# Performance work log

Measured on AMD Instinct MI355X. Metric: run time of the kernel, lower is better.

## Reference

```python
import jax, jax.numpy as jnp
from jax import lax
import numpy as np


D_MODEL = 1024
BATCH = 8
SEQ = 2048
DEPTH = 4
DEC_BATCH = 128
DEC_SEQ = 4

HEAD_DIM = 64
MIX_WIDTH = D_MODEL
H_A = MIX_WIDTH // 256
H_B = MIX_WIDTH // 128
KV_HEADS = 2
GQA_GROUP = H_B // KV_HEADS
H_C = MIX_WIDTH // 256
W_A = H_A * HEAD_DIM
W_B = H_B * HEAD_DIM
W_KV = KV_HEADS * HEAD_DIM
W_C = H_C * HEAD_DIM
CHUNK = 128
WINDOW = 128
CONV_W = 3
D_FF = ((8 * D_MODEL) // 3 + 255) // 256 * 256
EPS = 1e-6
NEG = -1e30
SCALE = HEAD_DIM ** -0.5
PROJ_SIZES = [W_A, W_A, W_B, W_KV, W_KV, W_C, W_C, W_C]
IN_WIDTH = sum(PROJ_SIZES)
PROJ_SPLITS = np.cumsum(PROJ_SIZES)[:-1].tolist()


def rms_norm(x, g):
    xf = x.astype(jnp.float32)
    y = xf * lax.rsqrt(jnp.mean(xf * xf, axis=-1, keepdims=True) + EPS)
    return (y * g.astype(jnp.float32)).astype(x.dtype)


def head_layer_norm(v, g):
    vf = v.astype(jnp.float32)
    mu = jnp.mean(vf, axis=-1, keepdims=True)
    var = jnp.mean(jnp.square(vf - mu), axis=-1, keepdims=True)
    return ((vf - mu) * lax.rsqrt(var + EPS) * g.astype(jnp.float32)).astype(v.dtype)


def swiglu(x, w_gu, w_down):
    gate, up = jnp.split(x @ w_gu, 2, axis=-1)
    return (jax.nn.silu(gate) * up) @ w_down


def half_ffn(x, g_pre, g_post, w_gu, w_down):
    return x + 0.5 * rms_norm(swiglu(rms_norm(x, g_pre), w_gu, w_down), g_post)


def alibi_slopes():
    return jnp.asarray(2.0 ** (-8.0 * np.arange(1, H_B + 1) / H_B), dtype=jnp.float32)


def sink_softmax(scores, sink):
    sink = sink.astype(jnp.float32)
    m = jnp.maximum(jnp.max(scores, axis=-1, keepdims=True), sink)
    p = jnp.exp(scores - m)
    return p / (jnp.sum(p, axis=-1, keepdims=True) + jnp.exp(sink - m))


def chunk_mlp(ua, va, w_sgu, b_sgu, g_sgu):
    B, S, _ = ua.shape
    L = min(S, CHUNK)
    n = S // L
    u = jax.nn.gelu(ua, approximate=False).reshape(B, n, L, H_A, HEAD_DIM)
    v = head_layer_norm(jax.nn.gelu(va, approximate=False).reshape(B, S, H_A, HEAD_DIM),
                        g_sgu.reshape(H_A, HEAD_DIM))
    w = jnp.where(jnp.tril(jnp.ones((L, L), dtype=bool)), w_sgu[:, :L, :L], 0)
    mix = jnp.einsum('hts,bnshd->bnthd', w, v.reshape(B, n, L, H_A, HEAD_DIM))
    mix = mix + b_sgu[:, :L].T[None, None, :, :, None]
    return (u * mix).reshape(B, S, W_A), v


def swa_prompt(q, k, v, sinks, slopes):
    B, S = q.shape[:2]
    nb = S // WINDOW
    qb = q.reshape(B, nb, WINDOW, KV_HEADS, GQA_GROUP, HEAD_DIM)

    def band(t):
        tb = t.reshape(B, nb, WINDOW, KV_HEADS, HEAD_DIM)
        prev = jnp.pad(tb[:, :-1], ((0, 0), (1, 0), (0, 0), (0, 0), (0, 0)))
        return jnp.concatenate([prev, tb], axis=2)

    kb, vb = band(k), band(v)
    kpos = jnp.arange(2 * WINDOW)
    dist = (WINDOW + jnp.arange(WINDOW))[:, None] - kpos[None, :]
    valid = ((dist >= 0) & (dist < WINDOW))[None] & \
        ((jnp.arange(nb) > 0)[:, None, None] | (kpos >= WINDOW)[None, None, :])
    scores = jnp.einsum('bnqkgd,bnskd->bnkgqs', qb, kb,
                        preferred_element_type=jnp.float32) * SCALE
    scores = scores - slopes.reshape(KV_HEADS, GQA_GROUP)[:, :, None, None] * dist.astype(jnp.float32)
    scores = jnp.where(valid[None, :, None, None], scores, NEG)
    probs = sink_softmax(scores, sinks.reshape(KV_HEADS, GQA_GROUP)[:, :, None, None])
    out = jnp.einsum('bnkgqs,bnskd->bnqkgd', probs.astype(vb.dtype), vb)
    return out.reshape(B, S, W_B)


def swa_sample(q, k, v, k_buf, v_buf, sinks, slopes):
    Bd, T = q.shape[:2]
    k_all = jnp.concatenate([k_buf, k], axis=1)
    v_all = jnp.concatenate([v_buf, v], axis=1)
    dist = (WINDOW + jnp.arange(T))[:, None] - jnp.arange(WINDOW + T)[None, :]
    valid = (dist >= 0) & (dist < WINDOW)
    scores = jnp.einsum('btkgd,bskd->bkgts', q, k_all,
                        preferred_element_type=jnp.float32) * SCALE
    scores = scores - slopes.reshape(KV_HEADS, GQA_GROUP)[:, :, None, None] * dist.astype(jnp.float32)
    scores = jnp.where(valid[None, None, None], scores, NEG)
    probs = sink_softmax(scores, sinks.reshape(KV_HEADS, GQA_GROUP)[:, :, None, None])
    out = jnp.einsum('bkgts,bskd->btkgd', probs.astype(v_all.dtype), v_all)
    return out.reshape(Bd, T, W_B), k_all[:, T:], v_all[:, T:]


def short_conv(zp, w_conv, T):
    y = zp[:, 0:T] * w_conv[0]
    for j in range(1, CONV_W):
        y = y + zp[:, j:j + T] * w_conv[j]
    return y


def merge_groups(ya, yb, yc, g_out, w_out):
    ga, gb, gc = jnp.split(g_out, [W_A, W_A + W_B])
    y = jnp.concatenate([rms_norm(ya, ga), rms_norm(yb, gb), rms_norm(yc, gc)], axis=-1)
    return y @ w_out


def mixer_prompt(h, w_in, w_out, g_out, w_sgu, b_sgu, g_sgu, sinks, w_conv, slopes):
    B, S, _ = h.shape
    ua, va, q, k, v, gb, gc, hc = jnp.split(h @ w_in, PROJ_SPLITS, axis=-1)
    ya, _ = chunk_mlp(ua, va, w_sgu, b_sgu, g_sgu)
    k = k.reshape(B, S, KV_HEADS, HEAD_DIM)
    v = v.reshape(B, S, KV_HEADS, HEAD_DIM)
    yb = swa_prompt(q.reshape(B, S, KV_HEADS, GQA_GROUP, HEAD_DIM), k, v, sinks, slopes)
    z = gc * hc
    zp = jnp.pad(z, ((0, 0), (CONV_W - 1, 0), (0, 0)))
    yc = gb * short_conv(zp, w_conv, S)
    y = merge_groups(ya, yb, yc, g_out, w_out)
    return y, k[:, S - WINDOW:], v[:, S - WINDOW:], z[:, S - (CONV_W - 1):]


def mixer_sample(h, k_buf, v_buf, conv_buf, w_in, w_out, g_out, w_sgu, b_sgu, g_sgu, sinks, w_conv, slopes):
    Bd, T, _ = h.shape
    ua, va, q, k, v, gb, gc, hc = jnp.split(h @ w_in, PROJ_SPLITS, axis=-1)
    ya, v_sgu = chunk_mlp(ua, va, w_sgu, b_sgu, g_sgu)
    yb, k_new, v_new = swa_sample(q.reshape(Bd, T, KV_HEADS, GQA_GROUP, HEAD_DIM),
                                  k.reshape(Bd, T, KV_HEADS, HEAD_DIM),
                                  v.reshape(Bd, T, KV_HEADS, HEAD_DIM),
                                  k_buf, v_buf, sinks, slopes)
    z = gc * hc
    zp = jnp.concatenate([conv_buf, z], axis=1)
    yc = gb * short_conv(zp, w_conv, T)
    y = merge_groups(ya, yb, yc, g_out, w_out)
    return y, v_sgu, k_new, v_new, zp[:, T:]


def setup_inputs(seed: int = 0) -> dict:
    key = jax.random.key(seed)
    ks = jax.random.split(key, 16)
    f32 = jnp.float32

    def nrm(k, shape, s):
        return jax.random.normal(k, shape, f32) * s

    return {
        "x_prompt": nrm(ks[0], (BATCH, SEQ, D_MODEL), 1.0),
        "x_sample": nrm(ks[1], (DEC_BATCH, DEC_SEQ, D_MODEL), 1.0),
        "cache_swa_k": nrm(ks[2], (DEPTH, DEC_BATCH, WINDOW, KV_HEADS, HEAD_DIM), 1.0),
        "cache_swa_v": nrm(ks[3], (DEPTH, DEC_BATCH, WINDOW, KV_HEADS, HEAD_DIM), 1.0),
        "cache_conv": nrm(ks[4], (DEPTH, DEC_BATCH, CONV_W - 1, W_C), 1.0),
        "norm_g": 1.0 + nrm(ks[5], (DEPTH, 6, D_MODEL), 0.05),
        "w_ffn_gu": nrm(ks[6], (DEPTH, 2, D_MODEL, 2 * D_FF), D_MODEL ** -0.5),
        "w_ffn_down": nrm(ks[7], (DEPTH, 2, D_FF, D_MODEL), D_FF ** -0.5),
        "w_mix_in": nrm(ks[8], (DEPTH, D_MODEL, IN_WIDTH), D_MODEL ** -0.5),
        "w_mix_out": nrm(ks[9], (DEPTH, MIX_WIDTH, D_MODEL), MIX_WIDTH ** -0.5),
        "g_mix_out": 1.0 + nrm(ks[10], (DEPTH, MIX_WIDTH), 0.05),
        "w_sgu": nrm(ks[11], (DEPTH, H_A, CHUNK, CHUNK), CHUNK ** -0.5),
        "b_sgu": 1.0 + nrm(ks[12], (DEPTH, H_A, CHUNK), 0.1),
        "g_sgu": 1.0 + nrm(ks[13], (DEPTH, W_A), 0.05),
        "attn_sinks": nrm(ks[14], (DEPTH, H_B), 1.0),
        "w_conv": nrm(ks[15], (DEPTH, CONV_W, W_C), CONV_W ** -0.5),
    }


def reference(x_prompt, x_sample, cache_swa_k, cache_swa_v, cache_conv, norm_g, w_ffn_gu, w_ffn_down,
              w_mix_in, w_mix_out, g_mix_out, w_sgu, b_sgu, g_sgu, attn_sinks, w_conv):
    slopes = alibi_slopes()
    xp, xs = x_prompt, x_sample
    sgu_s, kp_l, vp_l, ks_l, vs_l, cp_l, cs_l = [], [], [], [], [], [], []
    for l in range(DEPTH):
        g = norm_g[l]
        xp = half_ffn(xp, g[0], g[1], w_ffn_gu[l, 0], w_ffn_down[l, 0])
        xs = half_ffn(xs, g[0], g[1], w_ffn_gu[l, 0], w_ffn_down[l, 0])
        mp, kp, vp, cp = mixer_prompt(rms_norm(xp, g[2]), w_mix_in[l], w_mix_out[l], g_mix_out[l],
                                      w_sgu[l], b_sgu[l], g_sgu[l], attn_sinks[l], w_conv[l], slopes)
        xp = xp + rms_norm(mp, g[3])
        ms, vsg, kn, vn, cn = mixer_sample(rms_norm(xs, g[2]), cache_swa_k[l], cache_swa_v[l], cache_conv[l],
                                           w_mix_in[l], w_mix_out[l], g_mix_out[l], w_sgu[l], b_sgu[l],
                                           g_sgu[l], attn_sinks[l], w_conv[l], slopes)
        xs = xs + rms_norm(ms, g[3])
        xp = half_ffn(xp, g[4], g[5], w_ffn_gu[l, 1], w_ffn_down[l, 1])
        xs = half_ffn(xs, g[4], g[5], w_ffn_gu[l, 1], w_ffn_down[l, 1])
        sgu_s.append(vsg)
        kp_l.append(kp)
        vp_l.append(vp)
        ks_l.append(kn)
        vs_l.append(vn)
        cp_l.append(cp)
        cs_l.append(cn)
    return (xp, xs, jnp.stack(sgu_s), jnp.stack(kp_l), jnp.stack(vp_l), jnp.stack(ks_l),
            jnp.stack(vs_l), jnp.stack(cp_l), jnp.stack(cs_l))
```

## Files before the change

kernel.hip:

```cpp
#include <hip/hip_runtime.h>
#include <hip/hip_cooperative_groups.h>
#include <cstdio>
namespace cg = cooperative_groups;

#define LAS __attribute__((address_space(3)))
typedef unsigned short bf16_t;
typedef short bf16x8 __attribute__((ext_vector_type(8)));
typedef short s16x4 __attribute__((ext_vector_type(4)));
typedef float f32x2 __attribute__((ext_vector_type(2)));
typedef float f32x4 __attribute__((ext_vector_type(4)));
typedef float f32x16 __attribute__((ext_vector_type(16)));
typedef unsigned u32x2 __attribute__((ext_vector_type(2)));
typedef unsigned u32x4 __attribute__((ext_vector_type(4)));
typedef __bf16 bf16v2 __attribute__((ext_vector_type(2)));

constexpr int TP = 16384, TS = 512, T = TP + TS, DM = 1024, FF = 2816, NGU = 2 * FF, NIN = 2048, PW = 1792, DEPTH = 4;
constexpr float EPS = 1e-6f;
constexpr float NEGF = -1e30f;
constexpr float LOG2E = 1.4426950408889634f;
constexpr int PC_U = 0, PC_V = 256, PC_Q = 512, PC_K = 1024, PC_VV = 1152, PC_GB = 1280, PC_Z = 1536;
constexpr size_t O_SGUV = 17301504, O_KP = 17825792, O_VP = 18350080, O_KS = 18874368, O_VS = 27262976, O_CP = 35651584, O_CS = 35667968;
constexpr size_t WS_XB = 0;
constexpr size_t WS_RS = WS_XB + (size_t)T * DM * 2;
constexpr size_t WS_ACT = WS_RS + (size_t)T * 16;
// ... 152 lines not shown
#pragma unroll
        for (int ai = 0; ai < 2; ++ai)
#pragma unroll
            for (int m = 0; m < 4; ++m) { float* rowp = C + (size_t)(row0 + ai * HALF + m * 16) * ldc + col0;
#pragma unroll
                for (int bj = 0; bj < 2; ++bj)
#pragma unroll
                    for (int n = 0; n < 2; ++n) *(f32x4*)(rowp + bj * HALF + n * 16) = acc[ai][bj][m][n]; }
    }
};
struct EpiSwiglu {
    static constexpr bool PERM = true, AFTER_DRAIN = false;
    bf16_t* O; const float* rs;
    __device__ __forceinline__ void operator()(const f32x4 (&acc)[2][2][4][2], const Unit& u, int wr, int wc, int fr, int fq) const {
        const int row0 = u.pm * BM + wr * 64 + fr, col0 = u.pn * HALF + wc * 32 + 8 * fq;
#pragma unroll
        for (int ai = 0; ai < 2; ++ai)
#pragma unroll
            for (int m = 0; m < 4; ++m) { const int row = row0 + ai * HALF + m * 16; const float s = rs_of(rs, row);
                const float c1 = -s * LOG2E, s2 = s * s; u32x4 w;
#pragma unroll
                for (int n = 0; n < 2; ++n)
#pragma unroll
                    for (int jp = 0; jp < 2; ++jp) { const f32x2 g = {acc[ai][0][m][n][2 * jp], acc[ai][0][m][n][2 * jp + 1]}, up = {acc[ai][1][m][n][2 * jp], acc[ai][1][m][n][2 * jp + 1]};
                        const f32x2 t = g * c1; f32x2 e; e.x = __builtin_amdgcn_exp2f(t.x); e.y = __builtin_amdgcn_exp2f(t.y);
                        const f32x2 d = e + 1.0f; f32x2 r; r.x = __builtin_amdgcn_rcpf(d.x); r.y = __builtin_amdgcn_rcpf(d.y);
                        const f32x2 o = (g * up) * (r * s2);
                        w[2 * n + jp] = pk2(o.x, o.y); }
                *(u32x4*)(O + (size_t)row * FF + col0) = w; }
    }
};
struct EpiMixIn {
    static constexpr bool PERM = true, AFTER_DRAIN = false;
    bf16_t* P; const float* rs;
    __device__ __forceinline__ void operator()(const f32x4 (&acc)[2][2][4][2], const Unit& u, int wr, int wc, int fr, int fq) const {
        const int row0 = u.pm * BM + wr * 64 + fr, pn = u.pn;
        if (pn >= 6) {
            const int col0 = PC_Z + HALF * (pn - 6) + wc * 32 + 8 * fq;
#pragma unroll
            for (int ai = 0; ai < 2; ++ai)
#pragma unroll
                for (int m = 0; m < 4; ++m) { const int row = row0 + ai * HALF + m * 16; const float s = rs_of(rs, row), s2 = s * s;
                    const f32x4 v0 = acc[ai][0][m][0] * acc[ai][1][m][0] * s2, v1 = acc[ai][0][m][1] * acc[ai][1][m][1] * s2;
                    u32x4 w; w.x = pk2(v0[0], v0[1]); w.y = pk2(v0[2], v0[3]); w.z = pk2(v1[0], v1[1]); w.w = pk2(v1[2], v1[3]);
                    *(u32x4*)(P + (size_t)row * PW + col0) = w; }
        } else {
            const int col0 = BM * pn + wc * 32 + 8 * fq;
#pragma unroll
            for (int ai = 0; ai < 2; ++ai)
#pragma unroll
                for (int m = 0; m < 4; ++m) { const int row = row0 + ai * HALF + m * 16; const float s = rs_of(rs, row);
#pragma unroll
                    for (int bj = 0; bj < 2; ++bj) { f32x4 v0 = acc[ai][bj][m][0] * s, v1 = acc[ai][bj][m][1] * s;
                        if (pn < 2) { v0 = gelu4(v0); v1 = gelu4(v1); }
                        u32x4 w; w.x = pk2(v0[0], v0[1]); w.y = pk2(v0[2], v0[3]); w.z = pk2(v1[0], v1[1]); w.w = pk2(v1[2], v1[3]);
                        *(u32x4*)(P + (size_t)row * PW + col0 + bj * HALF) = w; } }
        }
    }
};


struct EpiResNorm {
    static constexpr bool PERM = true, AFTER_DRAIN = true;
    float* Xf; bf16_t* XB; float* PS1; float* PS2; unsigned* cnt; const float* g; float coef; unsigned target;
    __device__ __forceinline__ void fused(const f32x4 (&acc)[2][2][4][2], const Unit& u, int wr, int wc, int fr, int fq, LAS unsigned char* lds, int wid, int lane) const {
        LAS float* tab = (LAS float*)lds;
        LAS float* scl = tab + 1024;
        const int tid = wid * 64 + lane;
#pragma unroll
        for (int ai = 0; ai < 2; ++ai)
#pragma unroll
            for (int m = 0; m < 4; ++m) { float p = 0.f;
#pragma unroll
                for (int bj = 0; bj < 2; ++bj)
#pragma unroll
                    for (int n = 0; n < 2; ++n) { const f32x4 v = acc[ai][bj][m][n]; p += (v[0] * v[0] + v[1] * v[1]) + (v[2] * v[2] + v[3] * v[3]); }
                p += __shfl_xor(p, 16); p += __shfl_xor(p, 32);
                if (fq == 0) tab[(ai * HALF + wr * 64 + m * 16 + fr) * 4 + wc] = p; }
        __syncthreads();
        if (tid < 256) { const f32x4 t4 = *(const LAS f32x4*)(tab + tid * 4);
            __hip_atomic_store(PS1 + (size_t)u.pn * TP + (u.pm * BM + tid), (t4[0] + t4[1]) + (t4[2] + t4[3]), __ATOMIC_RELAXED, __HIP_MEMORY_SCOPE_AGENT); }
        asm volatile("s_waitcnt vmcnt(0)" ::: "memory");
        __syncthreads();
        if (tid == 0) { unsigned* c = cnt + CW_CNT(u.pm);
            __hip_atomic_fetch_add(c, 1u, __ATOMIC_RELAXED, __HIP_MEMORY_SCOPE_AGENT);
            unsigned sp = 0; while (__hip_atomic_load(c, __ATOMIC_RELAXED, __HIP_MEMORY_SCOPE_AGENT) < target) { __builtin_amdgcn_s_sleep(1); if (++sp > (1u << 24)) break; }
            asm volatile("s_waitcnt vmcnt(0)" ::: "memory"); }
        __syncthreads();
        if (tid < 256) { const float* p = PS1 + (u.pm * BM + tid); float t = 0.f;
#pragma unroll
            for (int k = 0; k < 4; ++k) t += __hip_atomic_load(p + (size_t)k * TP, __ATOMIC_RELAXED, __HIP_MEMORY_SCOPE_AGENT);
            scl[tid] = fast_rsqrt(t * (1.f / DM) + EPS) * coef; }
        __syncthreads();
        const int col0 = u.pn * BM + wc * 32 + 8 * fq;
        f32x4 gv[2][2];
#pragma unroll
        for (int bj = 0; bj < 2; ++bj)
#pragma unroll
            for (int n = 0; n < 2; ++n) gv[bj][n] = *(const f32x4*)(g + col0 + bj * HALF + 4 * n);
        u32x4 xw[2][4][2];
#pragma unroll
        for (int ai = 0; ai < 2; ++ai)
#pragma unroll
            for (int m = 0; m < 4; ++m)
#pragma unroll
                for (int bj = 0; bj < 2; ++bj) xw[ai][m][bj] = *(const u32x4*)(XB + ((size_t)u.pm * BM + ai * HALF + wr * 64 + m * 16 + fr) * DM + col0 + bj * HALF);
#pragma unroll
        for (int ai = 0; ai < 2; ++ai)
#pragma unroll
            for (int m = 0; m < 4; ++m) { const int lrow = ai * HALF + wr * 64 + m * 16 + fr; const size_t row = (size_t)u.pm * BM + lrow; const float sc = scl[lrow]; float p2 = 0.f;
#pragma unroll
                for (int bj = 0; bj < 2; ++bj) { const u32x4 w = xw[ai][m][bj];
                    f32x4 x0 = {bflo(w.x), bfhi(w.x), bflo(w.y), bfhi(w.y)}, x1 = {bflo(w.z), bfhi(w.z), bflo(w.w), bfhi(w.w)};
                    x0 = x0 + acc[ai][bj][m][0] * gv[bj][0] * sc; x1 = x1 + acc[ai][bj][m][1] * gv[bj][1] * sc;
                    p2 += ((x0[0] * x0[0] + x0[1] * x0[1]) + (x0[2] * x0[2] + x0[3] * x0[3])) + ((x1[0] * x1[0] + x1[1] * x1[1]) + (x1[2] * x1[2] + x1[3] * x1[3]));
                    u32x4 o; o.x = pk2(x0[0], x0[1]); o.y = pk2(x0[2], x0[3]); o.z = pk2(x1[0], x1[1]); o.w = pk2(x1[2], x1[3]);
                    *(u32x4*)(XB + row * DM + col0 + bj * HALF) = o;
                    if (Xf) { *(f32x4*)(Xf + row * DM + col0 + bj * HALF) = x0; *(f32x4*)(Xf + row * DM + col0 + bj * HALF + 4) = x1; } }
                p2 += __shfl_xor(p2, 16); p2 += __shfl_xor(p2, 32);
                if (fq == 0) tab[lrow * 4 + wc] = p2; }
        __syncthreads();
        if (tid < 256) { const f32x4 t4 = *(const LAS f32x4*)(tab + tid * 4); PS2[(size_t)(u.pm * BM + tid) * 4 + u.pn] = (t4[0] + t4[1]) + (t4[2] + t4[3]); }
        __syncthreads();
    }
};

template <class Epi, bool ALIGN_EPI = false, bool SP2 = false>
__device__ __forceinline__ void gemm_phase(LAS unsigned char* lds, const Gemm g, const StaticOrder& S, const Epi& E) {
    const int tid = opaque_tid(), wid = __builtin_amdgcn_readfirstlane(tid >> 6), lane = tid & 63, wr = wid >> 2, wc = wid & 3, fr = lane & 15, fq = lane >> 4;
    const int K = g.K, nt = K / BK;
    unsigned voffA[2], voffB[2];
#pragma unroll
    for (int i = 0; i < 2; ++i) { int R, C; stage_rc(tid * 16 + i * 8192, R, C); const int Rb = Epi::PERM ? ((R & ~31) + perm32(R & 31)) : R;
        voffA[i] = (unsigned)(R * K + C) * 2u; voffB[i] = (unsigned)(Rb * K + C) * 2u; }
    const size_t kstep = (size_t)(BK * 2);
    const size_t hstep = (size_t)HALF * K * 2;
    const size_t tstep = 2 * hstep;
    const unsigned ldsw = (unsigned)wid * 1024u;
    const int aoff = lds_byte(wr * 64 + fr, fq * 8), boff = lds_byte(wc * 32 + fr, fq * 8);
#define PG8_SA(b, h) (((b) * 2 + (h)) * HTB)
#define PG8_SB(b, h) ((4 + (b) * 2 + (h)) * HTB)
#define PG8_STAGE(bufoff, gbase, voff) do { _Pragma("unroll") for (int _i = 0; _i < 2; ++_i) \
        __builtin_amdgcn_global_load_lds((const unsigned*)((const char*)(gbase) + (voff)[_i]), (LAS unsigned*)(lds + (bufoff) + ldsw + _i * 8192), 16, 0, 0); } while (0)
#define PG8_LDA(dst, b, h) do { _Pragma("unroll") for (int m = 0; m < 4; ++m) _Pragma("unroll") for (int k = 0; k < 2; ++k) dst[m][k] = *(const LAS bf16x8*)(lds + PG8_SA(b, h) + aoff + m * 2048 + k * 1024); } while (0)
#define PG8_LDB(dst, b, h) do { _Pragma("unroll") for (int n = 0; n < 2; ++n) _Pragma("unroll") for (int k = 0; k < 2; ++k) dst[n][k] = *(const LAS bf16x8*)(lds + PG8_SB(b, h) + boff + n * 2048 + k * 1024); } while (0)
#define PG8_MMA(ai, bj, At, Bt) do { __builtin_amdgcn_s_setprio(1); _Pragma("unroll") for (int m = 0; m < 4; ++m) _Pragma("unroll") for (int n = 0; n < 2; ++n) _Pragma("unroll") for (int k = 0; k < 2; ++k) \
        acc[ai][bj][m][n] = __builtin_amdgcn_mfma_f32_16x16x32_bf16(Bt[n][k], At[m][k], acc[ai][bj][m][n], 0, 0, 0); __builtin_amdgcn_s_setprio(0); } while (0)
#define PG8_WAIT_V(n) asm volatile("s_waitcnt vmcnt(" #n ")" ::: "memory")
#define PG8_WAIT_L(n) asm volatile("s_waitcnt lgkmcnt(" #n ")" ::: "memory")
#define PG8_BAR __builtin_amdgcn_s_barrier()
#define PG8_SCHED __builtin_amdgcn_sched_barrier(0)
    Unit cur, nxt; int ui = 0;
    if (!S.next(0, cur)) return;
    f32x4 acc[2][2][4][2];
#pragma unroll
    for (int a = 0; a < 2; ++a)
#pragma unroll
        for (int b = 0; b < 2; ++b)
#pragma unroll
            for (int m = 0; m < 4; ++m)
#pragma unroll
                for (int n = 0; n < 2; ++n) acc[a][b][m][n] = (f32x4){0.f, 0.f, 0.f, 0.f};
    bf16x8 At[4][2], B0[2][2], B1[2][2];
    const char* cA = (const char*)g.A + (size_t)cur.pm * tstep; const char* cB = (const char*)g.Bt + (size_t)cur.pn * tstep;
    if constexpr (SP2) {
        PG8_STAGE(PG8_SB(0, 0), cB, voffB); PG8_STAGE(PG8_SB(0, 1), cB + hstep, voffB); PG8_STAGE(PG8_SA(0, 0), cA, voffA); PG8_STAGE(PG8_SA(0, 1), cA + hstep, voffA);
        if (wr == 1) PG8_BAR;
        PG8_WAIT_V(2); PG8_BAR;
        PG8_STAGE(PG8_SB(1, 0), cB + kstep, voffB); PG8_STAGE(PG8_SA(1, 0), cA + kstep, voffA); PG8_STAGE(PG8_SB(1, 1), cB + hstep + kstep, voffB);
        PG8_WAIT_V(6); PG8_BAR;
    } else {
        PG8_STAGE(PG8_SB(0, 0), cB, voffB); PG8_STAGE(PG8_SA(0, 0), cA, voffA); PG8_STAGE(PG8_SB(0, 1), cB + hstep, voffB); PG8_STAGE(PG8_SA(0, 1), cA + hstep, voffA);
        if (wr == 1) PG8_BAR;
        PG8_WAIT_V(4); PG8_BAR;
        PG8_STAGE(PG8_SB(1, 0), cB + kstep, voffB); PG8_STAGE(PG8_SA(1, 0), cA + kstep, voffA); PG8_STAGE(PG8_SB(1, 1), cB + hstep + kstep, voffB);
        PG8_WAIT_V(6); PG8_BAR;
    }
    for (;;) {
        const bool has_next = S.next(ui + 1, nxt);
        const char* nA = has_next ? (const char*)g.A + (size_t)nxt.pm * tstep : cA; const char* nB = has_next ? (const char*)g.Bt + (size_t)nxt.pn * tstep : cB;
        for (int t = 0; t < nt; t += 2) {
            const bool last = (t == nt - 2);
            const char* a1 = cA + (size_t)(t + 1) * kstep;
            const char* a2 = last ? nA : cA + (size_t)(t + 2) * kstep; const char* b2 = last ? nB : cB + (size_t)(t + 2) * kstep;
            const char* a3 = a2 + kstep; const char* b3 = b2 + kstep;
            if constexpr (SP2) {
            PG8_LDB(B0, 0, 0); PG8_LDB(B1, 0, 1); PG8_SCHED; PG8_LDA(At, 0, 0); PG8_STAGE(PG8_SA(1, 1), a1 + hstep, voffA);
            PG8_WAIT_V(8); PG8_WAIT_L(0); PG8_BAR; PG8_MMA(0, 0, At, B0); PG8_MMA(0, 1, At, B1); PG8_BAR; PG8_SCHED;
            PG8_LDA(At, 0, 1); PG8_STAGE(PG8_SB(0, 0), b2, voffB); PG8_STAGE(PG8_SB(0, 1), b2 + hstep, voffB); PG8_STAGE(PG8_SA(0, 0), a2, voffA);
// ... 319 lines not shown
__device__ __forceinline__ void mixer_sgu_item(const Args& a, int l, int b, int nb, LAS unsigned char* lds) {
    const int tid = opaque_tid(), lane = tid & 63, wave = __builtin_amdgcn_readfirstlane(tid >> 6), half = lane >> 5, l32 = lane & 31;
    constexpr int VS = 136;
    LAS bf16_t* vT = (LAS bf16_t*)lds;
    LAS float* ssq = (LAS float*)(lds + 4 * 64 * VS * 2);
    constexpr int YST = 264;
    LAS bf16_t* yaL = (LAS bf16_t*)(lds + 4 * 64 * VS * 2 + 2304);
    const bf16_t* P = (const bf16_t*)(a.ws + WS_P); bf16_t* Y = (bf16_t*)(a.ws + WS_Y); const bf16_t* WSG = (const bf16_t*)(a.ws + WS_WSGU);
    const int R0 = b * 2048 + nb * 128;
    {
        const int s = tid & 127, h = tid >> 7;
        const u32x4* src = (const u32x4*)(P + (size_t)(R0 + s) * PW + PC_V + h * 64);
        float v[64]; float sum = 0.f;
#pragma unroll
        for (int j = 0; j < 8; ++j) { const u32x4 w = src[j]; v[8 * j] = bflo(w.x); v[8 * j + 1] = bfhi(w.x); v[8 * j + 2] = bflo(w.y); v[8 * j + 3] = bfhi(w.y);
            v[8 * j + 4] = bflo(w.z); v[8 * j + 5] = bfhi(w.z); v[8 * j + 6] = bflo(w.w); v[8 * j + 7] = bfhi(w.w); }
#pragma unroll
        for (int d = 0; d < 64; ++d) sum += v[d];
        const float mean = sum * (1.f / 64.f); float var = 0.f;
#pragma unroll
        for (int d = 0; d < 64; ++d) { v[d] -= mean; var += v[d] * v[d]; }
        const float rstd = fast_rsqrt(var * (1.f / 64.f) + EPS);
        const float* gs = a.g_sgu + l * 256 + h * 64;
#pragma unroll
        for (int d = 0; d < 64; ++d) vT[(h * 64 + d) * VS + s] = f2bf(v[d] * rstd * gs[d]);
    }
    __syncthreads();
    {
        const int h = wave >> 1, th = wave & 1;
        for (int tt2 = 0; tt2 < 2; ++tt2) { const int tt = th * 2 + tt2; const int t = tt * 32 + l32; const size_t row = (size_t)R0 + t;
            f32x16 acc[2];
#pragma unroll
            for (int i = 0; i < 16; ++i) { acc[0][i] = 0.f; acc[1][i] = 0.f; }
            const bf16_t* wrow = WSG + ((size_t)(l * 4 + h) * 128 + t) * 128;
            bf16x8 wf[8];
#pragma unroll
            for (int ks = 0; ks < 8; ++ks) wf[ks] = *(const bf16x8*)(wrow + ks * 16 + half * 8);
#pragma unroll
            for (int ks = 0; ks < 8; ++ks) {
#pragma unroll
                for (int dt = 0; dt < 2; ++dt) { const bf16x8 vf = *(const LAS bf16x8*)(vT + (h * 64 + dt * 32 + l32) * VS + ks * 16 + half * 8); acc[dt] = MFMA32(vf, wf[ks], acc[dt]); }
            }
            const float bias = a.b_sgu[l * 512 + h * 128 + t]; float sq = 0.f;
#pragma unroll
            for (int dt = 0; dt < 2; ++dt)
#pragma unroll
                for (int i4 = 0; i4 < 4; ++i4) { const int d0 = dt * 32 + 8 * i4 + 4 * half;
                    const u32x2 uw = *(const u32x2*)(P + row * PW + PC_U + h * 64 + d0);
                    const float v0 = bflo(uw.x) * (acc[dt][4 * i4] + bias), v1 = bfhi(uw.x) * (acc[dt][4 * i4 + 1] + bias), v2 = bflo(uw.y) * (acc[dt][4 * i4 + 2] + bias), v3 = bfhi(uw.y) * (acc[dt][4 * i4 + 3] + bias);
                    sq += v0 * v0 + v1 * v1 + v2 * v2 + v3 * v3;
                    u32x2 w; w.x = pk2(v0, v1); w.y = pk2(v2, v3); *(LAS u32x2*)(yaL + t * YST + h * 64 + d0) = w; }
            sq += __shfl_xor(sq, 32);
            if (half == 0) ssq[h * 128 + t] = sq;
        }
    }
    {
        const int c = 4 * lane;
        const f32x4 w0 = *(const f32x4*)(a.w_conv + (l * 3 + 0) * 256 + c), w1 = *(const f32x4*)(a.w_conv + (l * 3 + 1) * 256 + c), w2 = *(const f32x4*)(a.w_conv + (l * 3 + 2) * 256 + c);
        u32x2 zw[18], gw[16];
        const int t0 = wave * 16, sq0 = nb * 128 + t0; const size_t row0 = (size_t)R0 + t0;
#pragma unroll
        for (int k = 0; k < 18; ++k) { zw[k] = (u32x2){0u, 0u}; if (sq0 + k - 2 >= 0) zw[k] = *(const u32x2*)(P + (row0 + k - 2) * PW + PC_Z + c); }
#pragma unroll
        for (int k = 0; k < 16; ++k) gw[k] = *(const u32x2*)(P + (row0 + k) * PW + PC_GB + c);
#pragma unroll
        for (int k = 0; k < 16; ++k) { const int t = t0 + k; const size_t row = row0 + k;
            const f32x4 za = {bflo(zw[k].x), bfhi(zw[k].x), bflo(zw[k].y), bfhi(zw[k].y)}, zb = {bflo(zw[k + 1].x), bfhi(zw[k + 1].x), bflo(zw[k + 1].y), bfhi(zw[k + 1].y)},
                        zc = {bflo(zw[k + 2].x), bfhi(zw[k + 2].x), bflo(zw[k + 2].y), bfhi(zw[k + 2].y)};
            const f32x4 gb = {bflo(gw[k].x), bfhi(gw[k].x), bflo(gw[k].y), bfhi(gw[k].y)};
            const f32x4 y = gb * (za * w0 + zb * w1 + zc * w2);
            const float ss = wave_sum(y[0] * y[0] + y[1] * y[1] + y[2] * y[2] + y[3] * y[3]); const float sc = fast_rsqrt(ss * (1.f / 256.f) + EPS);
            u32x2 w; w.x = pk2(y[0] * sc, y[1] * sc); w.y = pk2(y[2] * sc, y[3] * sc); *(u32x2*)(Y + row * DM + 768 + c) = w;
            if (nb == 15 && t >= 126) *(f32x4*)(a.out + O_CP + ((size_t)(l * 8 + b) * 2 + (t - 126)) * 256 + c) = zc; }
    }
    __syncthreads();
#pragma unroll
    for (int k = 0; k < 8; ++k) { const int i = tid + 512 * k, r = i >> 5, c = i & 31; const float sc = fast_rsqrt(((ssq[r] + ssq[128 + r]) + (ssq[256 + r] + ssq[384 + r])) * (1.f / 256.f) + EPS);
        const u32x4 w = *(const LAS u32x4*)(yaL + r * YST + c * 8); u32x4 o;
        o.x = pk2(bflo(w.x) * sc, bfhi(w.x) * sc); o.y = pk2(bflo(w.y) * sc, bfhi(w.y) * sc); o.z = pk2(bflo(w.z) * sc, bfhi(w.z) * sc); o.w = pk2(bflo(w.w) * sc, bfhi(w.w) * sc);
        *(u32x4*)(Y + (size_t)(R0 + r) * DM + c * 8) = o; }
    __syncthreads();
}

__device__ __forceinline__ void mixer_sample_item(const Args& a, int l, int b, LAS unsigned char* lds, int part) {
    const int tid = opaque_tid(), lane = tid & 63, wave = __builtin_amdgcn_readfirstlane(tid >> 6);
    LAS float* qS = (LAS float*)lds;
    LAS float* ybS = qS + 2048;
    LAS float* vS = ybS + 2048;
    LAS float* pS = vS + 1024;
    const bf16_t* P = (const bf16_t*)(a.ws + WS_P); bf16_t* Y = (bf16_t*)(a.ws + WS_Y); const bf16_t* WSG = (const bf16_t*)(a.ws + WS_WSGU);
    const size_t R = (size_t)TP + b * 4;
    if (part == 0) { for (int i = tid; i < 2048; i += 512) { const int t = i >> 9, c = i & 511; qS[i] = bf2f(P[(R + t) * PW + PC_Q + c]); } }
    else if (wave < 4) { const int t = wave; float xh[4];
#pragma unroll
        for (int h = 0; h < 4; ++h) xh[h] = bf2f(P[(R + t) * PW + PC_V + h * 64 + lane]);
#pragma unroll
        for (int h = 0; h < 4; ++h) { const float x = xh[h]; const float mean = wave_sum(x) * (1.f / 64.f); const float dx = x - mean;
            const float var = wave_sum(dx * dx) * (1.f / 64.f); const float v = dx * fast_rsqrt(var + EPS) * a.g_sgu[l * 256 + h * 64 + lane];
            vS[t * 256 + h * 64 + lane] = v; a.out[O_SGUV + ((size_t)(l * 128 + b) * 4 + t) * 256 + h * 64 + lane] = v; }
    } else { const int t = wave - 4, c = 4 * lane;
        const f32x4 w0 = *(const f32x4*)(a.w_conv + (l * 3 + 0) * 256 + c), w1 = *(const f32x4*)(a.w_conv + (l * 3 + 1) * 256 + c), w2 = *(const f32x4*)(a.w_conv + (l * 3 + 2) * 256 + c);
        f32x4 zp[3];
#pragma unroll
        for (int j = 0; j < 3; ++j) { const int i = t + j;
            if (i < 2) zp[j] = *(const f32x4*)(a.cache_conv + ((size_t)(l * 128 + b) * 2 + i) * 256 + c);
            else { const u32x2 zw = *(const u32x2*)(P + (R + i - 2) * PW + PC_Z + c); zp[j] = (f32x4){bflo(zw.x), bfhi(zw.x), bflo(zw.y), bfhi(zw.y)}; } }
        const u32x2 gw = *(const u32x2*)(P + (R + t) * PW + PC_GB + c); const f32x4 gb = {bflo(gw.x), bfhi(gw.x), bflo(gw.y), bfhi(gw.y)};
        const f32x4 y = gb * (zp[0] * w0 + zp[1] * w1 + zp[2] * w2);
        const float ss = wave_sum(y[0] * y[0] + y[1] * y[1] + y[2] * y[2] + y[3] * y[3]); const float sc = fast_rsqrt(ss * (1.f / 256.f) + EPS);
        u32x2 w; w.x = pk2(y[0] * sc, y[1] * sc); w.y = pk2(y[2] * sc, y[3] * sc); *(u32x2*)(Y + (R + t) * DM + 768 + c) = w;
        if (t >= 2) *(f32x4*)(a.out + O_CS + ((size_t)(l * 128 + b) * 2 + (t - 2)) * 256 + c) = zp[2];
    }
    __syncthreads();
    if (part == 1 && wave < 4) { const int t = wave; float ya[4]; float ss = 0.f;
#pragma unroll
        for (int h = 0; h < 4; ++h) { float mix = a.b_sgu[l * 512 + h * 128 + t];
#pragma unroll
            for (int s = 0; s < 4; ++s) mix += bf2f(WSG[((size_t)(l * 4 + h) * 128 + t) * 128 + s]) * vS[s * 256 + h * 64 + lane];
            ya[h] = bf2f(P[(R + t) * PW + PC_U + h * 64 + lane]) * mix; ss += ya[h] * ya[h]; }
        ss = wave_sum(ss); const float sc = fast_rsqrt(ss * (1.f / 256.f) + EPS);
#pragma unroll
        for (int h = 0; h < 4; ++h) Y[(R + t) * DM + h * 64 + lane] = f2bf(ya[h] * sc);
    }
    if (part == 0) {
        const int h = wave, kvh = h >> 2;
        const float slope = __builtin_amdgcn_exp2f(-(float)(h + 1)); const float sink = a.sinks[l * 8 + h];
        const float* ck = a.cache_k + (size_t)(l * 128 + b) * 128 * 128 + kvh * 64; const float* cv = a.cache_v + (size_t)(l * 128 + b) * 128 * 128 + kvh * 64;
        float sc[3][4];
#pragma unroll
        for (int j = 0; j < 3; ++j)
#pragma unroll
            for (int t = 0; t < 4; ++t) sc[j][t] = 0.f;
#pragma unroll 1
        for (int hh = 0; hh < 4; ++hh) {
            f32x4 kv0[4], kv1[4]; u32x2 kw[4];
#pragma unroll
            for (int d = 0; d < 4; ++d) { kv0[d] = *(const f32x4*)(ck + (size_t)lane * 128 + (hh * 4 + d) * 4); kv1[d] = *(const f32x4*)(ck + (size_t)(lane + 64) * 128 + (hh * 4 + d) * 4);
                kw[d] = (u32x2){0u, 0u}; if (lane < 4) kw[d] = *(const u32x2*)(P + (R + lane) * PW + PC_K + kvh * 64 + (hh * 4 + d) * 4); }
#pragma unroll
            for (int d = 0; d < 4; ++d)
#pragma unroll
                for (int t = 0; t < 4; ++t) { const f32x4 qv = *(const LAS f32x4*)(qS + t * 512 + h * 64 + (hh * 4 + d) * 4);
                    sc[0][t] += kv0[d][0] * qv[0] + kv0[d][1] * qv[1] + kv0[d][2] * qv[2] + kv0[d][3] * qv[3];
                    sc[1][t] += kv1[d][0] * qv[0] + kv1[d][1] * qv[1] + kv1[d][2] * qv[2] + kv1[d][3] * qv[3];
                    sc[2][t] += bflo(kw[d].x) * qv[0] + bfhi(kw[d].x) * qv[1] + bflo(kw[d].y) * qv[2] + bfhi(kw[d].y) * qv[3]; }
        }
#pragma unroll
        for (int t = 0; t < 4; ++t) { float val[3]; float mx = NEGF;
#pragma unroll
            for (int j = 0; j < 3; ++j) { const int kk = lane + 64 * j, dist = 128 + t - kk; const bool valid = (kk < 132) && (dist >= 0) && (dist < 128);
                val[j] = valid ? sc[j][t] * 0.125f - slope * (float)dist : NEGF; mx = fmaxf(mx, val[j]); }
            mx = fmaxf(wave_max(mx), sink); float sum = 0.f;
#pragma unroll
            for (int j = 0; j < 3; ++j) { val[j] = __builtin_amdgcn_exp2f((val[j] - mx) * LOG2E); sum += val[j]; }
            sum = wave_sum(sum); const float inv = 1.0f / (sum + __builtin_amdgcn_exp2f((sink - mx) * LOG2E));
#pragma unroll
            for (int j = 0; j < 3; ++j) { const int kk = lane + 64 * j; if (kk < 132) pS[(wave * 4 + t) * 136 + kk] = val[j] * inv; }
        }
        LDS_WAIT(); __builtin_amdgcn_wave_barrier();
        { const int d4 = (lane & 15) * 4, kq = lane >> 4;
          f32x4 o[4];
#pragma unroll
          for (int t = 0; t < 4; ++t) o[t] = (f32x4){0.f, 0.f, 0.f, 0.f};
#pragma unroll
          for (int bt = 0; bt < 4; ++bt) { f32x4 vv[8];
#pragma unroll
              for (int i = 0; i < 8; ++i) vv[i] = *(const f32x4*)(cv + (size_t)((bt * 8 + i) * 4 + kq) * 128 + d4);
#pragma unroll
              for (int i = 0; i < 8; ++i)
#pragma unroll
                  for (int t = 0; t < 4; ++t) o[t] += vv[i] * pS[(wave * 4 + t) * 136 + (bt * 8 + i) * 4 + kq];
              asm volatile("" ::: "memory"); }
          { const u32x2 vw = *(const u32x2*)(P + (R + kq) * PW + PC_VV + kvh * 64 + d4); const f32x4 vn = {bflo(vw.x), bfhi(vw.x), bflo(vw.y), bfhi(vw.y)};
#pragma unroll
            for (int t = 0; t < 4; ++t) o[t] += vn * pS[(wave * 4 + t) * 136 + 128 + kq]; }
#pragma unroll
          for (int t = 0; t < 4; ++t)
#pragma unroll
              for (int c = 0; c < 4; ++c) { float x = o[t][c]; x += __shfl_xor(x, 16); x += __shfl_xor(x, 32); o[t][c] = x; }
          if (kq == 0) {
#pragma unroll
              for (int t = 0; t < 4; ++t) *(LAS f32x4*)(ybS + t * 512 + h * 64 + d4) = o[t]; }
        }
    }
    __syncthreads();
    if (part == 0 && wave < 4) { const int t = wave; float v[8]; float ss = 0.f;
#pragma unroll
        for (int j = 0; j < 8; ++j) { v[j] = ybS[t * 512 + lane * 8 + j]; ss += v[j] * v[j]; }
        ss = wave_sum(ss); const float sc = fast_rsqrt(ss * (1.f / 512.f) + EPS);
        u32x4 w; w.x = pk2(v[0] * sc, v[1] * sc); w.y = pk2(v[2] * sc, v[3] * sc); w.z = pk2(v[4] * sc, v[5] * sc); w.w = pk2(v[6] * sc, v[7] * sc);
        *(u32x4*)(Y + (R + t) * DM + 256 + lane * 8) = w;
    }
    if (part == 1) { f32x4 kv[8], vv[8];
#pragma unroll
      for (int k = 0; k < 8; ++k) { const int i = tid + 512 * k, w = i >> 5, c4 = (i & 31) * 4;
          if (w < 124) { kv[k] = *(const f32x4*)(a.cache_k + ((size_t)(l * 128 + b) * 128 + w + 4) * 128 + c4); vv[k] = *(const f32x4*)(a.cache_v + ((size_t)(l * 128 + b) * 128 + w + 4) * 128 + c4); }
          else { const u32x2 kw = *(const u32x2*)(P + (R + w - 124) * PW + PC_K + c4), vw = *(const u32x2*)(P + (R + w - 124) * PW + PC_VV + c4);
              kv[k] = (f32x4){bflo(kw.x), bfhi(kw.x), bflo(kw.y), bfhi(kw.y)}; vv[k] = (f32x4){bflo(vw.x), bfhi(vw.x), bflo(vw.y), bfhi(vw.y)}; } }
#pragma unroll
      for (int k = 0; k < 8; ++k) { const int i = tid + 512 * k, w = i >> 5, c4 = (i & 31) * 4;
          *(f32x4*)(a.out + O_KS + ((size_t)(l * 128 + b) * 128 + w) * 128 + c4) = kv[k]; *(f32x4*)(a.out + O_VS + ((size_t)(l * 128 + b) * 128 + w) * 128 + c4) = vv[k]; } }
    __syncthreads();
}

__global__ void __launch_bounds__(512) mega_fwd(Args a_in) {
#if defined(__HIP_DEVICE_COMPILE__)
    extern __shared__ __attribute__((aligned(16))) unsigned char lds_raw[];
    LAS unsigned char* lds = (LAS unsigned char*)lds_raw;
    cg::grid_group grid = cg::this_grid();
    typedef const __attribute__((address_space(4))) Args* KArgsPtr;
    KArgsPtr ap0 = (KArgsPtr)__builtin_amdgcn_kernarg_segment_ptr();
#define ARGS() ({ KArgsPtr p_ = ap0; asm volatile("" : "+s"(p_)); *p_; })
    const int G = gridDim.x;
    volatile LAS unsigned* bst = (volatile LAS unsigned*)(lds + LDS_BYTES - 16);
    if (threadIdx.x == 0) { bst[0] = 0u; bst[1] = 0u; const Args a = ARGS(); (void)xb_add((unsigned*)(a.ws + WS_BAR) + XB_XCNT(xb_xcc_id()), 1u); }
    __syncthreads();
#define GBAR() do { const Args a_ = ARGS(); xcd_barrier((unsigned*)(a_.ws + WS_BAR), bst); } while (0)
    for (int rep = 0; rep < REP_PRO; ++rep) { const Args a = ARGS(); phase_prologue(a, lds); }
    { const Args a = ARGS(); if (a.ws == nullptr) grid.sync(); }
    GBAR();
    for (int l = 0; l < DEPTH; ++l) {
        for (int step = 0; step < 3; ++step) {
            if (step != 1) {
                const int f = step >> 1, mat = l * 2 + f;
                for (int rep = 0; rep < REP_GEMM; ++rep) { const Args a = ARGS(); unsigned char* ws = a.ws;
                  pg8::Gemm g{(const bf16_t*)(ws + WS_XB), (const bf16_t*)(ws + WS_WGU) + (size_t)mat * NGU * DM, T, NGU, DM}; pg8::StaticOrder S; S.init(T, NGU, G, (int)blockIdx.x);
                  pg8::EpiSwiglu E{(bf16_t*)(ws + WS_ACT), (const float*)(ws + WS_RS)}; pg8::gemm_phase<pg8::EpiSwiglu, true, true>(lds, g, S, E); }
                GBAR();
                { const Args a = ARGS(); unsigned char* ws = a.ws; const int inst = l * 3 + step;
                  pg8::Gemm g{(const bf16_t*)(ws + WS_ACT), (const bf16_t*)(ws + WS_WDN) + (size_t)mat * DM * FF, TP, DM, FF}; pg8::StaticOrder S; S.init(TP, DM, G, (int)blockIdx.x);
                  SEpiF32 SE{(float*)(ws + WS_DM), DM};
                  for (int it = blockIdx.x; it < 256; it += G) { const int n0[2] = {(it & 15) * 64, (it & 15) * 64 + 32}; small_gemm_item<2, 11, SEpiF32>(lds, g.A, g.Bt, FF, TP + (it >> 4) * 32, n0, SE); small_items_done((unsigned*)(ws + WS_BAR)); }
                  const float* gn = a.norm_g + (l * 6 + (f ? 5 : 1)) * DM;
                  const bool last = (inst == 11);
                  pg8::EpiResNorm E{last ? a.out : (float*)nullptr, (bf16_t*)(ws + WS_XB), (float*)(ws + WS_PS1), (float*)(ws + WS_RS), (unsigned*)(ws + WS_BAR), gn, 0.5f, 4u * (unsigned)(inst + 1)};
                  pg8::gemm_phase<pg8::EpiResNorm, false, true>(lds, g, S, E);
                  sample_resnorm(a, gn, 0.5f, 256u * (unsigned)(inst + 1), last); }
                GBAR();
            } else {
                for (int rep = 0; rep < REP_GEMM; ++rep) { const Args a = ARGS(); unsigned char* ws = a.ws;
                  pg8::Gemm g{(const bf16_t*)(ws + WS_XB), (const bf16_t*)(ws + WS_WIN) + (size_t)l * NIN * DM, TP, NIN, DM}; pg8::StaticOrder S; S.init(TP, NIN, G, (int)blockIdx.x);
                  pg8::EpiMixIn E{(bf16_t*)(ws + WS_P), (const float*)(ws + WS_RS)}; pg8::gemm_phase<pg8::EpiMixIn, true, true>(lds, g, S, E);
                  SEpiMixIn SE{(bf16_t*)(ws + WS_P), (const float*)(ws + WS_RS)};
                  for (int it = blockIdx.x; it < 256; it += G) { const int cg_ = it & 15; int n0[4];
                      if (cg_ < 12) { n0[0] = cg_ * 128; n0[1] = n0[0] + 32; n0[2] = n0[0] + 64; n0[3] = n0[0] + 96; }
                      else { const int q = cg_ - 12; n0[0] = 1536 + 256 * (q >> 1) + 64 * (q & 1); n0[1] = n0[0] + 32; n0[2] = n0[0] + 128; n0[3] = n0[0] + 160; }
                      small_gemm_item<4, 8, SEpiMixIn>(lds, g.A, g.Bt, DM, TP + (it >> 4) * 32, n0, SE); } }
                GBAR();
                for (int rep = 0; rep < REP_MIX; ++rep) {
                    for (int it = blockIdx.x; it < 256; it += G) {
                        if (it < 128) { for (int r2 = 0; r2 < REP_ATT; ++r2) { const Args a = ARGS(); mixer_att_item(a, l, it >> 4, it & 15, lds); }
                            for (int r2 = 0; r2 < REP_SMP; ++r2) { const Args a = ARGS(); mixer_sample_item(a, l, it, lds, 1); } }
                        else { for (int r2 = 0; r2 < REP_SGU; ++r2) { const Args a = ARGS(); mixer_sgu_item(a, l, (it - 128) >> 4, (it - 128) & 15, lds); }
                            for (int r2 = 0; r2 < REP_SMP; ++r2) { const Args a = ARGS(); mixer_sample_item(a, l, it - 128, lds, 0); } }
                    }
                }
                GBAR();
                { const Args a = ARGS(); unsigned char* ws = a.ws; const int inst = l * 3 + step;
                  pg8::Gemm g{(const bf16_t*)(ws + WS_Y), (const bf16_t*)(ws + WS_WOUT) + (size_t)l * DM * DM, TP, DM, DM}; pg8::StaticOrder S; S.init(TP, DM, G, (int)blockIdx.x);
                  SEpiF32 SE{(float*)(ws + WS_DM), DM};
                  for (int it = blockIdx.x; it < 256; it += G) { const int n0[2] = {(it & 15) * 64, (it & 15) * 64 + 32}; small_gemm_item<2, 8, SEpiF32>(lds, g.A, g.Bt, DM, TP + (it >> 4) * 32, n0, SE); small_items_done((unsigned*)(ws + WS_BAR)); }
                  const float* gn = a.norm_g + (l * 6 + 3) * DM;
                  pg8::EpiResNorm E{(float*)nullptr, (bf16_t*)(ws + WS_XB), (float*)(ws + WS_PS1), (float*)(ws + WS_RS), (unsigned*)(ws + WS_BAR), gn, 1.0f, 4u * (unsigned)(inst + 1)};
                  pg8::gemm_phase<pg8::EpiResNorm, false, true>(lds, g, S, E);
                  sample_resnorm(a, gn, 1.0f, 256u * (unsigned)(inst + 1), false); }
                GBAR();
            }
        }
    }
#undef GBAR
#undef ARGS
#endif
}

extern "C" void kernel_launch(void* const* d_in, const int* in_sizes, int n_in, void* d_out, int out_size, void* d_ws, size_t ws_size, hipStream_t stream) {
    static int grid_blocks = 0;
    if (!grid_blocks) {
        int dev = 0, cus = 0, per_cu = 0;
        hipGetDevice(&dev);
        hipDeviceGetAttribute(&cus, hipDeviceAttributeMultiprocessorCount, dev);
        hipFuncSetAttribute((const void*)mega_fwd, hipFuncAttributeMaxDynamicSharedMemorySize, LDS_BYTES);
        hipOccupancyMaxActiveBlocksPerMultiprocessor(&per_cu, (const void*)mega_fwd, 512, LDS_BYTES);
        if (per_cu < 1) per_cu = 1;
        grid_blocks = cus * per_cu;
        if (ws_size < WS_END) fprintf(stderr, "kernel_launch: workspace too small (%zu < %zu)\n", ws_size, (size_t)WS_END);
    }
    Args a{};
    a.x_prompt = (const float*)d_in[0]; a.x_sample = (const float*)d_in[1]; a.cache_k = (const float*)d_in[2]; a.cache_v = (const float*)d_in[3]; a.cache_conv = (const float*)d_in[4];
    a.norm_g = (const float*)d_in[5]; a.w_gu = (const float*)d_in[6]; a.w_down = (const float*)d_in[7]; a.w_in = (const float*)d_in[8]; a.w_out = (const float*)d_in[9];
    a.g_out = (const float*)d_in[10]; a.w_sgu = (const float*)d_in[11]; a.b_sgu = (const float*)d_in[12]; a.g_sgu = (const float*)d_in[13]; a.sinks = (const float*)d_in[14]; a.w_conv = (const float*)d_in[15];
    a.out = (float*)d_out; a.ws = (unsigned char*)d_ws;
    hipMemsetAsync((char*)d_ws + WS_BAR, 0, CTL_BYTES, stream);
    void* args[] = {&a};
    hipError_t e = hipLaunchCooperativeKernel((const void*)mega_fwd, dim3(grid_blocks), dim3(512), args, LDS_BYTES, stream);
    if (e != hipSuccess) fprintf(stderr, "cooperative launch failed: %s (grid %d)\n", hipGetErrorString(e), grid_blocks);
}
```

Baseline: 3.186 ms.

## Merge split sample-mixer halves into one item and hoist residual loads before spin-wait

The sample-group mixer work was split into two parts, each run by a block that also handled a prompt attention or SGU item. It is now one item per sample batch row, scheduled after the prompt items with a rotated block offset so these items land on different blocks. The SGU mixing loop skips the causally zero weights. In the residual-norm GEMM epilogue, the residual tile loads from XB are issued before the cross-block counter spin-wait, so their latency overlaps the wait. This trades the earlier interleaving of prompt and sample work for fewer duplicated loads and syncs, and raises register pressure from holding the residual tiles across the barrier.

```diff
diff --git a/kernel.hip b/kernel.hip
--- a/kernel.hip
+++ b/kernel.hip
@@ -258,6 +258,14 @@
             __hip_atomic_store(PS1 + (size_t)u.pn * TP + (u.pm * BM + tid), (t4[0] + t4[1]) + (t4[2] + t4[3]), __ATOMIC_RELAXED, __HIP_MEMORY_SCOPE_AGENT); }
         asm volatile("s_waitcnt vmcnt(0)" ::: "memory");
         __syncthreads();
+        const int col0 = u.pn * BM + wc * 32 + 8 * fq;
+        u32x4 xw[2][4][2];
+#pragma unroll
+        for (int ai = 0; ai < 2; ++ai)
+#pragma unroll
+            for (int m = 0; m < 4; ++m)
+#pragma unroll
+                for (int bj = 0; bj < 2; ++bj) xw[ai][m][bj] = *(const u32x4*)(XB + ((size_t)u.pm * BM + ai * HALF + wr * 64 + m * 16 + fr) * DM + col0 + bj * HALF);
         if (tid == 0) { unsigned* c = cnt + CW_CNT(u.pm);
             __hip_atomic_fetch_add(c, 1u, __ATOMIC_RELAXED, __HIP_MEMORY_SCOPE_AGENT);
             unsigned sp = 0; while (__hip_atomic_load(c, __ATOMIC_RELAXED, __HIP_MEMORY_SCOPE_AGENT) < target) { __builtin_amdgcn_s_sleep(1); if (++sp > (1u << 24)) break; }
@@ -268,19 +276,11 @@
             for (int k = 0; k < 4; ++k) t += __hip_atomic_load(p + (size_t)k * TP, __ATOMIC_RELAXED, __HIP_MEMORY_SCOPE_AGENT);
             scl[tid] = fast_rsqrt(t * (1.f / DM) + EPS) * coef; }
         __syncthreads();
-        const int col0 = u.pn * BM + wc * 32 + 8 * fq;
         f32x4 gv[2][2];
 #pragma unroll
         for (int bj = 0; bj < 2; ++bj)
 #pragma unroll
             for (int n = 0; n < 2; ++n) gv[bj][n] = *(const f32x4*)(g + col0 + bj * HALF + 4 * n);
-        u32x4 xw[2][4][2];
-#pragma unroll
-        for (int ai = 0; ai < 2; ++ai)
-#pragma unroll
-            for (int m = 0; m < 4; ++m)
-#pragma unroll
-                for (int bj = 0; bj < 2; ++bj) xw[ai][m][bj] = *(const u32x4*)(XB + ((size_t)u.pm * BM + ai * HALF + wr * 64 + m * 16 + fr) * DM + col0 + bj * HALF);
 #pragma unroll
         for (int ai = 0; ai < 2; ++ai)
 #pragma unroll
@@ -766,7 +766,7 @@
     __syncthreads();
 }
 
-__device__ __forceinline__ void mixer_sample_item(const Args& a, int l, int b, LAS unsigned char* lds, int part) {
+__device__ __forceinline__ void mixer_sample_item(const Args& a, int l, int b, LAS unsigned char* lds) {
     const int tid = opaque_tid(), lane = tid & 63, wave = __builtin_amdgcn_readfirstlane(tid >> 6);
     LAS float* qS = (LAS float*)lds;
     LAS float* ybS = qS + 2048;
@@ -774,12 +774,9 @@
     LAS float* pS = vS + 1024;
     const bf16_t* P = (const bf16_t*)(a.ws + WS_P); bf16_t* Y = (bf16_t*)(a.ws + WS_Y); const bf16_t* WSG = (const bf16_t*)(a.ws + WS_WSGU);
     const size_t R = (size_t)TP + b * 4;
-    if (part == 0) { for (int i = tid; i < 2048; i += 512) { const int t = i >> 9, c = i & 511; qS[i] = bf2f(P[(R + t) * PW + PC_Q + c]); } }
-    else if (wave < 4) { const int t = wave; float xh[4];
-#pragma unroll
-        for (int h = 0; h < 4; ++h) xh[h] = bf2f(P[(R + t) * PW + PC_V + h * 64 + lane]);
-#pragma unroll
-        for (int h = 0; h < 4; ++h) { const float x = xh[h]; const float mean = wave_sum(x) * (1.f / 64.f); const float dx = x - mean;
+    for (int i = tid; i < 2048; i += 512) { const int t = i >> 9, c = i & 511; qS[i] = bf2f(P[(R + t) * PW + PC_Q + c]); }
+    if (wave < 4) { const int t = wave;
+        for (int h = 0; h < 4; ++h) { const float x = bf2f(P[(R + t) * PW + PC_V + h * 64 + lane]); const float mean = wave_sum(x) * (1.f / 64.f); const float dx = x - mean;
             const float var = wave_sum(dx * dx) * (1.f / 64.f); const float v = dx * fast_rsqrt(var + EPS) * a.g_sgu[l * 256 + h * 64 + lane];
             vS[t * 256 + h * 64 + lane] = v; a.out[O_SGUV + ((size_t)(l * 128 + b) * 4 + t) * 256 + h * 64 + lane] = v; }
     } else { const int t = wave - 4, c = 4 * lane;
@@ -796,17 +793,16 @@
         if (t >= 2) *(f32x4*)(a.out + O_CS + ((size_t)(l * 128 + b) * 2 + (t - 2)) * 256 + c) = zp[2];
     }
     __syncthreads();
-    if (part == 1 && wave < 4) { const int t = wave; float ya[4]; float ss = 0.f;
+    if (wave < 4) { const int t = wave; float ya[4]; float ss = 0.f;
 #pragma unroll
         for (int h = 0; h < 4; ++h) { float mix = a.b_sgu[l * 512 + h * 128 + t];
-#pragma unroll
-            for (int s = 0; s < 4; ++s) mix += bf2f(WSG[((size_t)(l * 4 + h) * 128 + t) * 128 + s]) * vS[s * 256 + h * 64 + lane];
+            for (int s = 0; s <= t; ++s) mix += bf2f(WSG[((size_t)(l * 4 + h) * 128 + t) * 128 + s]) * vS[s * 256 + h * 64 + lane];
             ya[h] = bf2f(P[(R + t) * PW + PC_U + h * 64 + lane]) * mix; ss += ya[h] * ya[h]; }
         ss = wave_sum(ss); const float sc = fast_rsqrt(ss * (1.f / 256.f) + EPS);
 #pragma unroll
         for (int h = 0; h < 4; ++h) Y[(R + t) * DM + h * 64 + lane] = f2bf(ya[h] * sc);
     }
-    if (part == 0) {
+    {
         const int h = wave, kvh = h >> 2;
         const float slope = __builtin_amdgcn_exp2f(-(float)(h + 1)); const float sink = a.sinks[l * 8 + h];
         const float* ck = a.cache_k + (size_t)(l * 128 + b) * 128 * 128 + kvh * 64; const float* cv = a.cache_v + (size_t)(l * 128 + b) * 128 * 128 + kvh * 64;
@@ -868,22 +864,18 @@
         }
     }
     __syncthreads();
-    if (part == 0 && wave < 4) { const int t = wave; float v[8]; float ss = 0.f;
+    if (wave < 4) { const int t = wave; float v[8]; float ss = 0.f;
 #pragma unroll
         for (int j = 0; j < 8; ++j) { v[j] = ybS[t * 512 + lane * 8 + j]; ss += v[j] * v[j]; }
         ss = wave_sum(ss); const float sc = fast_rsqrt(ss * (1.f / 512.f) + EPS);
         u32x4 w; w.x = pk2(v[0] * sc, v[1] * sc); w.y = pk2(v[2] * sc, v[3] * sc); w.z = pk2(v[4] * sc, v[5] * sc); w.w = pk2(v[6] * sc, v[7] * sc);
         *(u32x4*)(Y + (R + t) * DM + 256 + lane * 8) = w;
     }
-    if (part == 1) { f32x4 kv[8], vv[8];
-#pragma unroll
-      for (int k = 0; k < 8; ++k) { const int i = tid + 512 * k, w = i >> 5, c4 = (i & 31) * 4;
-          if (w < 124) { kv[k] = *(const f32x4*)(a.cache_k + ((size_t)(l * 128 + b) * 128 + w + 4) * 128 + c4); vv[k] = *(const f32x4*)(a.cache_v + ((size_t)(l * 128 + b) * 128 + w + 4) * 128 + c4); }
-          else { const u32x2 kw = *(const u32x2*)(P + (R + w - 124) * PW + PC_K + c4), vw = *(const u32x2*)(P + (R + w - 124) * PW + PC_VV + c4);
-              kv[k] = (f32x4){bflo(kw.x), bfhi(kw.x), bflo(kw.y), bfhi(kw.y)}; vv[k] = (f32x4){bflo(vw.x), bfhi(vw.x), bflo(vw.y), bfhi(vw.y)}; } }
-#pragma unroll
-      for (int k = 0; k < 8; ++k) { const int i = tid + 512 * k, w = i >> 5, c4 = (i & 31) * 4;
-          *(f32x4*)(a.out + O_KS + ((size_t)(l * 128 + b) * 128 + w) * 128 + c4) = kv[k]; *(f32x4*)(a.out + O_VS + ((size_t)(l * 128 + b) * 128 + w) * 128 + c4) = vv[k]; } }
+    for (int i = tid; i < 4096; i += 512) { const int w = i >> 5, c4 = (i & 31) * 4; f32x4 kv, vv;
+        if (w < 124) { kv = *(const f32x4*)(a.cache_k + ((size_t)(l * 128 + b) * 128 + w + 4) * 128 + c4); vv = *(const f32x4*)(a.cache_v + ((size_t)(l * 128 + b) * 128 + w + 4) * 128 + c4); }
+        else { const u32x2 kw = *(const u32x2*)(P + (R + w - 124) * PW + PC_K + c4), vw = *(const u32x2*)(P + (R + w - 124) * PW + PC_VV + c4);
+            kv = (f32x4){bflo(kw.x), bfhi(kw.x), bflo(kw.y), bfhi(kw.y)}; vv = (f32x4){bflo(vw.x), bfhi(vw.x), bflo(vw.y), bfhi(vw.y)}; }
+        *(f32x4*)(a.out + O_KS + ((size_t)(l * 128 + b) * 128 + w) * 128 + c4) = kv; *(f32x4*)(a.out + O_VS + ((size_t)(l * 128 + b) * 128 + w) * 128 + c4) = vv; }
     __syncthreads();
 }
 
@@ -933,11 +925,10 @@
                 GBAR();
                 for (int rep = 0; rep < REP_MIX; ++rep) {
                     for (int it = blockIdx.x; it < 256; it += G) {
-                        if (it < 128) { for (int r2 = 0; r2 < REP_ATT; ++r2) { const Args a = ARGS(); mixer_att_item(a, l, it >> 4, it & 15, lds); }
-                            for (int r2 = 0; r2 < REP_SMP; ++r2) { const Args a = ARGS(); mixer_sample_item(a, l, it, lds, 1); } }
-                        else { for (int r2 = 0; r2 < REP_SGU; ++r2) { const Args a = ARGS(); mixer_sgu_item(a, l, (it - 128) >> 4, (it - 128) & 15, lds); }
-                            for (int r2 = 0; r2 < REP_SMP; ++r2) { const Args a = ARGS(); mixer_sample_item(a, l, it - 128, lds, 0); } }
+                        if (it < 128) { for (int r2 = 0; r2 < REP_ATT; ++r2) { const Args a = ARGS(); mixer_att_item(a, l, it >> 4, it & 15, lds); } }
+                        else { for (int r2 = 0; r2 < REP_SGU; ++r2) { const Args a = ARGS(); mixer_sgu_item(a, l, (it - 128) >> 4, (it - 128) & 15, lds); } }
                     }
+                    for (int it = ((int)blockIdx.x >= 128 ? (int)blockIdx.x - 128 : (int)blockIdx.x + G - 128); it < 128; it += G) for (int r2 = 0; r2 < REP_SMP; ++r2) { const Args a = ARGS(); mixer_sample_item(a, l, it, lds); }
                 }
                 GBAR();
                 { const Args a = ARGS(); unsigned char* ws = a.ws; const int inst = l * 3 + step;
```

Result: no change. 3.161 ms (-0.8%).
